# Performance work log

Measured on AMD Instinct MI355X. Metric: run time of the kernel, lower is better.

Reference implementation:

```python
"""Hybrid decoder trunk: RWKV-7 time-mixing layers followed by MLA layers that share one latent K/V (YOCO-style),
each layer wrapped in a Conformer macaron pair of half-step SwiGLU FFNs, pre-RMSNorm, final RMSNorm.

Inputs:  x (BATCH, SEQ, D_MODEL) float32, positions (BATCH, SEQ) int32, plus all learned parameters.
Output:  (BATCH, SEQ, D_MODEL).
"""
import jax, jax.numpy as jnp
from jax import lax

D_MODEL = 1024
BATCH = 8
SEQ = 4096
DEPTH = 2

N_A_LAYERS = DEPTH // 2
N_B_LAYERS = DEPTH - N_A_LAYERS

RWKV_HEAD_SIZE = 64
RWKV_HEADS = D_MODEL // RWKV_HEAD_SIZE
DECAY_LORA = 64
AAA_LORA = 64
GATE_LORA = 128
GN_EPS = 64e-5

MLA_HEADS = 8
QK_NOPE_DIM = 128
QK_ROPE_DIM = 64
V_HEAD_DIM = 128
Q_LORA_RANK = 512
KV_LORA_RANK = 256
ROPE_THETA = 10000.0
Q_BLOCK = 128
MAX_POS_OFFSET = 2048

D_FF = 2816
RMS_EPS = 1e-6


def rmsnorm(x, g):
    xf = x.astype(jnp.float32)
    y = xf * lax.rsqrt(jnp.mean(xf * xf, axis=-1, keepdims=True) + RMS_EPS)
    return (y * g.astype(jnp.float32)).astype(x.dtype)


def swiglu(x, w_gate, w_up, w_down):
    return (jax.nn.silu(x @ w_gate) * (x @ w_up)) @ w_down


def rope_tables(positions):
    inv_freq = ROPE_THETA ** (-jnp.arange(0, QK_ROPE_DIM, 2, dtype=jnp.float32) / QK_ROPE_DIM)
    ang = positions.astype(jnp.float32)[..., None] * inv_freq
    return jnp.cos(ang), jnp.sin(ang)


def apply_rope(x, cos, sin):
    half = x.shape[-1] // 2
    xf = x.astype(jnp.float32)
    x1, x2 = xf[..., :half], xf[..., half:]
    return jnp.concatenate([x1 * cos - x2 * sin, x2 * cos + x1 * sin], axis=-1).astype(x.dtype)


def wkv7_scan(r, decay, k, v, kk, a):
    B, S, H, N = r.shape

    def step(state, inp):
        r_t, w_t, k_t, v_t, kk_t, a_t = inp
        sa = jnp.einsum("bhvk,bhk->bhv", state, kk_t)
        state = (state * w_t[:, :, None, :]
                 - sa[..., None] * (kk_t * a_t)[:, :, None, :]
                 + v_t[..., None] * k_t[:, :, None, :])
        y_t = jnp.einsum("bhvk,bhk->bhv", state, r_t)
        return state, y_t

    xs = tuple(jnp.moveaxis(t, 1, 0) for t in (r, decay, k, v, kk, a))
    state0 = jnp.zeros((B, H, N, N), jnp.float32)
    _, ys = lax.scan(step, state0, xs)
    return jnp.moveaxis(ys, 0, 1)


def rwkv7_time_mix(x, mix, w_r, w_k, w_v, w_o, w0, w1, w2, a0, a1, a2, g1, g2, k_k, k_a, r_k, gn_w, gn_b):
    B, S, D = x.shape
    H, N = RWKV_HEADS, RWKV_HEAD_SIZE
    f32 = jnp.float32
    xx = jnp.pad(x, ((0, 0), (1, 0), (0, 0)))[:, :-1] - x
    xr, xw, xk, xv, xa, xg = (x + xx * mix[i] for i in range(6))
    r = xr @ w_r
    k = xk @ w_k
    v = xv @ w_v
    w_log = -jax.nn.softplus(-(w0 + jnp.tanh(xw @ w1) @ w2).astype(f32)) - 0.5
    decay = jnp.exp(-jnp.exp(w_log))
    a = jax.nn.sigmoid((a0 + (xa @ a1) @ a2).astype(f32))
    g = jax.nn.sigmoid(xg @ g1) @ g2
    kk = (k * k_k).astype(f32).reshape(B, S, H, N)
    kk = kk * lax.rsqrt(jnp.maximum(jnp.sum(kk * kk, axis=-1, keepdims=True), 1e-24))
    k = k.astype(f32) * (1.0 + (a - 1.0) * k_a.astype(f32))
    heads = lambda t: t.astype(f32).reshape(B, S, H, N)
    rh, kh, vh = heads(r), heads(k), heads(v)
    y = wkv7_scan(rh, heads(decay), kh, vh, kk, heads(a))
    mu = jnp.mean(y, axis=-1, keepdims=True)
    var = jnp.mean(jnp.square(y - mu), axis=-1, keepdims=True)
    yn = ((y - mu) * lax.rsqrt(var + GN_EPS)).reshape(B, S, D) * gn_w.astype(f32) + gn_b.astype(f32)
    bonus = jnp.sum(rh * kh * r_k.astype(f32), axis=-1, keepdims=True) * vh
    out = (yn + bonus.reshape(B, S, D)).astype(x.dtype) * g
    return out @ w_o


def mla_shared_kv(h, kv_norm_g, w_dkv, kv_latent_g, w_ukv, cos, sin):
    B, S, _ = h.shape
    ckv = rmsnorm(h, kv_norm_g) @ w_dkv
    c, k_rope = ckv[..., :KV_LORA_RANK], ckv[..., KV_LORA_RANK:]
    c = rmsnorm(c, kv_latent_g)
    kv = (c @ w_ukv).reshape(B, S, MLA_HEADS, QK_NOPE_DIM + V_HEAD_DIM)
    k_nope, v = kv[..., :QK_NOPE_DIM], kv[..., QK_NOPE_DIM:]
    k_rope = apply_rope(k_rope, cos, sin)
    return k_nope, k_rope, v


def mla_attention(x, w_dq, q_latent_g, w_uq, w_o, k_nope, k_rope, v, cos, sin):
    B, S, _ = x.shape
    q = (rmsnorm(x @ w_dq, q_latent_g) @ w_uq).reshape(B, S, MLA_HEADS, QK_NOPE_DIM + QK_ROPE_DIM)
    q_nope = q[..., :QK_NOPE_DIM]
    q_rope = apply_rope(q[..., QK_NOPE_DIM:], cos[:, :, None, :], sin[:, :, None, :])
    scale = (QK_NOPE_DIM + QK_ROPE_DIM) ** -0.5
    outs = []
    for start in range(0, S, Q_BLOCK):
        end = start + Q_BLOCK
        s = (jnp.einsum("bqhd,bkhd->bhqk", q_nope[:, start:end], k_nope[:, :end])
             + jnp.einsum("bqhd,bkd->bhqk", q_rope[:, start:end], k_rope[:, :end]))
        s = s.astype(jnp.float32) * scale
        mask = (start + jnp.arange(Q_BLOCK))[:, None] >= jnp.arange(end)[None, :]
        p = jax.nn.softmax(jnp.where(mask, s, -1e30), axis=-1).astype(v.dtype)
        outs.append(jnp.einsum("bhqk,bkhd->bqhd", p, v[:, :end]))
    o = jnp.concatenate(outs, axis=1).reshape(B, S, MLA_HEADS * V_HEAD_DIM)
    return o @ w_o


def setup_inputs(seed: int = 0) -> dict:
    key = jax.random.key(seed)
    k = jax.random.split(key, 40)
    f32 = jnp.float32
    D, H, N = D_MODEL, RWKV_HEADS, RWKV_HEAD_SIZE
    na, nb = N_A_LAYERS, N_B_LAYERS
    nrm = lambda i, shape, scale: jax.random.normal(k[i], shape, f32) * scale
    x = nrm(0, (BATCH, SEQ, D), 1.0)
    positions = (jnp.arange(SEQ, dtype=jnp.int32)[None, :]
                 + jax.random.randint(k[1], (BATCH, 1), 0, MAX_POS_OFFSET, dtype=jnp.int32))
    return {
        "x": x,
        "positions": positions,
        "norm_g": 1.0 + nrm(2, (DEPTH, 3, D), 0.02),
        "ffn_w_gate": nrm(3, (DEPTH, 2, D, D_FF), D ** -0.5),
        "ffn_w_up": nrm(4, (DEPTH, 2, D, D_FF), D ** -0.5),
        "ffn_w_down": nrm(5, (DEPTH, 2, D_FF, D), D_FF ** -0.5),
        "rwkv_mix": jax.random.uniform(k[6], (na, 6, D), f32),
        "rwkv_w_r": nrm(7, (na, D, D), D ** -0.5),
        "rwkv_w_k": nrm(8, (na, D, D), D ** -0.5),
        "rwkv_w_v": nrm(9, (na, D, D), D ** -0.5),
        "rwkv_w_o": nrm(10, (na, D, D), D ** -0.5),
        "rwkv_w0": jax.random.uniform(k[11], (na, D), f32, -3.0, 0.5),
        "rwkv_w1": nrm(12, (na, D, DECAY_LORA), D ** -0.5),
        "rwkv_w2": nrm(13, (na, DECAY_LORA, D), 0.1 * DECAY_LORA ** -0.5),
        "rwkv_a0": nrm(14, (na, D), 0.1),
        "rwkv_a1": nrm(15, (na, D, AAA_LORA), D ** -0.5),
        "rwkv_a2": nrm(16, (na, AAA_LORA, D), 0.1 * AAA_LORA ** -0.5),
        "rwkv_g1": nrm(17, (na, D, GATE_LORA), D ** -0.5),
        "rwkv_g2": nrm(18, (na, GATE_LORA, D), GATE_LORA ** -0.5),
        "rwkv_k_k": 0.85 + nrm(19, (na, D), 0.05),
        "rwkv_k_a": 1.0 + nrm(20, (na, D), 0.05),
        "rwkv_r_k": nrm(21, (na, H, N), 0.1),
        "rwkv_gn_w": 1.0 + nrm(22, (na, D), 0.02),
        "rwkv_gn_b": nrm(23, (na, D), 0.02),
        "kv_norm_g": 1.0 + nrm(24, (D,), 0.02),
        "mla_w_dkv": nrm(25, (D, KV_LORA_RANK + QK_ROPE_DIM), D ** -0.5),
        "mla_kv_latent_g": 1.0 + nrm(26, (KV_LORA_RANK,), 0.02),
        "mla_w_ukv": nrm(27, (KV_LORA_RANK, MLA_HEADS * (QK_NOPE_DIM + V_HEAD_DIM)), KV_LORA_RANK ** -0.5),
        "mla_w_dq": nrm(28, (nb, D, Q_LORA_RANK), D ** -0.5),
        "mla_q_latent_g": 1.0 + nrm(29, (nb, Q_LORA_RANK), 0.02),
        "mla_w_uq": nrm(30, (nb, Q_LORA_RANK, MLA_HEADS * (QK_NOPE_DIM + QK_ROPE_DIM)), Q_LORA_RANK ** -0.5),
        "mla_w_o": nrm(31, (nb, MLA_HEADS * V_HEAD_DIM, D), (MLA_HEADS * V_HEAD_DIM) ** -0.5),
        "final_norm_g": 1.0 + nrm(32, (D,), 0.02),
    }


def reference(x, positions, norm_g, ffn_w_gate, ffn_w_up, ffn_w_down,
              rwkv_mix, rwkv_w_r, rwkv_w_k, rwkv_w_v, rwkv_w_o, rwkv_w0, rwkv_w1, rwkv_w2,
              rwkv_a0, rwkv_a1, rwkv_a2, rwkv_g1, rwkv_g2, rwkv_k_k, rwkv_k_a, rwkv_r_k,
              rwkv_gn_w, rwkv_gn_b, kv_norm_g, mla_w_dkv, mla_kv_latent_g, mla_w_ukv,
              mla_w_dq, mla_q_latent_g, mla_w_uq, mla_w_o, final_norm_g):
    cos, sin = rope_tables(positions)
    h = x
    shared_kv = None
    for layer in range(DEPTH):
        if layer == N_A_LAYERS:
            shared_kv = mla_shared_kv(h, kv_norm_g, mla_w_dkv, mla_kv_latent_g, mla_w_ukv, cos, sin)
        h = h + 0.5 * swiglu(rmsnorm(h, norm_g[layer, 0]),
                             ffn_w_gate[layer, 0], ffn_w_up[layer, 0], ffn_w_down[layer, 0])
        hn = rmsnorm(h, norm_g[layer, 1])
        if layer < N_A_LAYERS:
            i = layer
            h = h + rwkv7_time_mix(hn, rwkv_mix[i], rwkv_w_r[i], rwkv_w_k[i], rwkv_w_v[i], rwkv_w_o[i],
                                   rwkv_w0[i], rwkv_w1[i], rwkv_w2[i], rwkv_a0[i], rwkv_a1[i], rwkv_a2[i],
                                   rwkv_g1[i], rwkv_g2[i], rwkv_k_k[i], rwkv_k_a[i], rwkv_r_k[i],
                                   rwkv_gn_w[i], rwkv_gn_b[i])
        else:
            j = layer - N_A_LAYERS
            k_nope, k_rope, v = shared_kv
            h = h + mla_attention(hn, mla_w_dq[j], mla_q_latent_g[j], mla_w_uq[j], mla_w_o[j],
                                  k_nope, k_rope, v, cos, sin)
        h = h + 0.5 * swiglu(rmsnorm(h, norm_g[layer, 2]),
                             ffn_w_gate[layer, 1], ffn_w_up[layer, 1], ffn_w_down[layer, 1])
    return rmsnorm(h, final_norm_g)
```

## Files before the change

### kernel.hip

```cpp
#include <hip/hip_runtime.h>
#include <hip/hip_cooperative_groups.h>
#include <cstdio>
#include <cstdint>
namespace cg = cooperative_groups;

#define LAS __attribute__((address_space(3)))
typedef unsigned short bf16_t;
typedef short bf16x8 __attribute__((ext_vector_type(8)));
typedef float f32x4 __attribute__((ext_vector_type(4)));
typedef float f32x16 __attribute__((ext_vector_type(16)));
typedef unsigned u32x4 __attribute__((ext_vector_type(4)));
typedef unsigned u32x2 __attribute__((ext_vector_type(2)));
typedef float f32x2 __attribute__((ext_vector_type(2)));

constexpr int T = 32768, D = 1024, FF = 2816, SEQ = 4096, NB = 8;
constexpr float RMS_EPS = 1e-6f, GN_EPS = 64e-5f;
constexpr float LOG2E = 1.4426950408889634f;
constexpr float QSCALE = 0.07216878364870322f * 1.4426950408889634f;

constexpr size_t MiB = 1u << 20;
constexpr size_t WS_SLOTH = MiB / 2;
constexpr size_t WS_SLOTC = WS_SLOTH + 2 * MiB;
constexpr size_t WS_SLOTQ = WS_SLOTC + MiB / 2;
constexpr size_t WS_W = 4 * MiB;
// ... 367 lines not shown
    __device__ __forceinline__ void operator()(const AccT& acc, const Unit& u, int wr, int wc, int fr, int fq) const {
        const int row0 = u.pm * 256 + wr * 64 + fr;
#pragma unroll
        for (int ai = 0; ai < 2; ++ai)
#pragma unroll
            for (int m = 0; m < 4; ++m) { const int row = row0 + ai * 128 + m * 16;
                const f32x4 s0 = *(const f32x4*)(slotsQ + (size_t)row * 8), s1 = *(const f32x4*)(slotsQ + (size_t)row * 8 + 4);
                const float rs = __builtin_amdgcn_rsqf((sum4(s0) + sum4(s1)) * (1.0f / 512.0f) + RMS_EPS) * QSCALE;
                if (u.pn < 4) {
#pragma unroll
                    for (int bj = 0; bj < 2; ++bj) *(u32x4*)(qn + (size_t)row * D + u.pn * 256 + bj * 128 + wc * 32 + fq * 8) = pack8(acc[ai][bj][m][0] * rs, acc[ai][bj][m][1] * rs);
                } else {
                    const int head = 4 * (u.pn - 4) + wc; f32x4 o1[2], o2[2];
#pragma unroll
                    for (int n = 0; n < 2; ++n) { const f32x4 c = *(const f32x4*)(cosT + (size_t)row * 32 + fq * 8 + n * 4), s = *(const f32x4*)(sinT + (size_t)row * 32 + fq * 8 + n * 4);
                        const f32x4 x1 = acc[ai][0][m][n] * rs, x2 = acc[ai][1][m][n] * rs; o1[n] = x1 * c - x2 * s; o2[n] = x2 * c + x1 * s; }
                    *(u32x4*)(qr + (size_t)row * 512 + head * 64 + fq * 8) = pack8(o1[0], o1[1]);
                    *(u32x4*)(qr + (size_t)row * 512 + head * 64 + 32 + fq * 8) = pack8(o2[0], o2[1]);
                } }
    }
};
struct EpiKnope {
    static constexpr bool PERM = true;
    bf16_t* O; const float* slotsC;
    __device__ __forceinline__ void operator()(const AccT& acc, const Unit& u, int wr, int wc, int fr, int fq) const {
        const int row0 = u.pm * 256 + wr * 64 + fr, col0 = u.pn * 256 + wc * 32 + 8 * fq;
#pragma unroll
        for (int ai = 0; ai < 2; ++ai)
#pragma unroll
            for (int m = 0; m < 4; ++m) { const int row = row0 + ai * 128 + m * 16; const f32x4 s = *(const f32x4*)(slotsC + (size_t)row * 4);
                const float rs = __builtin_amdgcn_rsqf(sum4(s) * (1.0f / 256.0f) + RMS_EPS);
#pragma unroll
                for (int bj = 0; bj < 2; ++bj) *(u32x4*)(O + (size_t)row * D + col0 + bj * 128) = pack8(acc[ai][bj][m][0] * rs, acc[ai][bj][m][1] * rs); }
    }
};
struct EpiVt {
    static constexpr bool PERM = true;
    bf16_t* O; const float* slotsC;
    __device__ __forceinline__ void operator()(const AccT& acc, const Unit& u, int wr, int wc, int fr, int fq) const {
        const int row0 = u.pm * 256 + wr * 64 + fr, col0 = u.pn * 256 + wc * 32 + 8 * fq;
        f32x4 rs[2][2];
#pragma unroll
        for (int bj = 0; bj < 2; ++bj)
#pragma unroll
            for (int n = 0; n < 2; ++n)
#pragma unroll
                for (int i = 0; i < 4; ++i) { const f32x4 s = *(const f32x4*)(slotsC + (size_t)(col0 + bj * 128 + n * 4 + i) * 4); rs[bj][n][i] = __builtin_amdgcn_rsqf(sum4(s) * (1.0f / 256.0f) + RMS_EPS); }
#pragma unroll
        for (int ai = 0; ai < 2; ++ai)
#pragma unroll
            for (int m = 0; m < 4; ++m) { const int row = row0 + ai * 128 + m * 16;
#pragma unroll
                for (int bj = 0; bj < 2; ++bj) *(u32x4*)(O + (size_t)row * T + col0 + bj * 128) = pack8(acc[ai][bj][m][0] * rs[bj][0], acc[ai][bj][m][1] * rs[bj][1]); }
    }
};

struct Args { const float* in[33]; const int* pos; float* out; unsigned char* ws; int ph_lo, ph_hi; };

struct Ctx { LAS unsigned char* lds; int vcu, G, wave; };

__device__ __forceinline__ void tr_item(const float* W, int ldw, int k0, int n0, const float* s1, const float* s2, int ks0, bf16_t* Bt, int ldb, int nd0, int kd0, LAS float* scr, int lane) {
    f32x4 v[8];
#pragma unroll
    for (int i = 0; i < 8; ++i) v[i] = *(const f32x4*)(W + (size_t)(k0 + 8 * i + (lane >> 3)) * ldw + n0 + 4 * (lane & 7));
#pragma unroll
    for (int i = 0; i < 8; ++i) { const int kk = 8 * i + (lane >> 3);
        float sc = s1 ? s1[ks0 + kk] : 1.0f; if (s2) sc -= s2[ks0 + kk];
        LAS float* d = scr + kk * 33 + 4 * (lane & 7);
        d[0] = sc * v[i][0]; d[1] = sc * v[i][1]; d[2] = sc * v[i][2]; d[3] = sc * v[i][3]; }
    asm volatile("s_waitcnt lgkmcnt(0)" ::: "memory");
    const int c = lane & 7;
#pragma unroll
    for (int j = 0; j < 4; ++j) { const int n = (lane >> 3) + 8 * j; const LAS float* s = scr + (8 * c) * 33 + n;
        u32x4 o; o.x = cvt_pk_bf16(s[0 * 33], s[1 * 33]); o.y = cvt_pk_bf16(s[2 * 33], s[3 * 33]); o.z = cvt_pk_bf16(s[4 * 33], s[5 * 33]); o.w = cvt_pk_bf16(s[6 * 33], s[7 * 33]);
        *(u32x4*)(Bt + (size_t)(nd0 + n) * ldb + kd0 + 8 * c) = o; }
    asm volatile("s_waitcnt lgkmcnt(0)" ::: "memory");
}
__device__ __forceinline__ void zero_item(bf16_t* Bt, int ldb, int nd0, int kd0, int lane) {
    const int c = lane & 7;
#pragma unroll
    for (int j = 0; j < 4; ++j) { const int n = (lane >> 3) + 8 * j; *(u32x4*)(Bt + (size_t)(nd0 + n) * ldb + kd0 + 8 * c) = (u32x4){0u, 0u, 0u, 0u}; }
}

__device__ __forceinline__ void p0_prologue(const Ctx& F, const Args& a) {
    unsigned char* ws = a.ws;
    const int tid = fresh_tid(F.wave), lane = tid & 63, wave = __builtin_amdgcn_readfirstlane(tid >> 6);
    LAS float* scr = (LAS float*)(F.lds + wave * 16384);
    const int gw = F.vcu * 8 + wave, NGW = F.G * 8;
    const float* norm_g = a.in[2];
    constexpr int I_UG = 16 * 176, I_UGX = 16 * 16, I_DN = 44 * 32, I_SQ = 16 * 32, I_LD = 32 * 8, I_LU = 4 * 96, I_KN = 4 * 32, I_DQ = 16 * 16, I_UQ = 8 * 48;
    constexpr int NITEMS = 4 * I_UG + I_UGX + 4 * I_DN + 4 * I_SQ + I_LD + I_LU + 2 * I_KN + I_DQ + I_UQ + I_SQ;
    for (int it = gw; it < NITEMS; it += NGW) {
        int r = it;
        if (r < 4 * I_UG) { const int q = r / I_UG; r -= q * I_UG; const int l = q >> 1, s = q & 1; const int kb = r / 176, nb = r % 176, pn = nb >> 3, jb = nb & 7;
            const float* src = (jb < 4 ? a.in[3] : a.in[4]) + (size_t)q * D * FF;
            tr_item(src, FF, 64 * kb, 128 * pn + 32 * (jb & 3), norm_g + (l * 3 + (s ? 2 : 0)) * D, nullptr, 64 * kb, (bf16_t*)(ws + W_UG) + (size_t)q * 6144 * D, D, 32 * nb, 64 * kb, scr, lane); continue; }
        r -= 4 * I_UG;
        if (r < I_UGX) { const int kb = r / 16, nb = r % 16; bf16_t* Bt = (bf16_t*)(ws + W_UG) + (size_t)2 * 6144 * D;
            int sc = -1; if (nb < 8) sc = 32 * nb; else if (nb == 8) sc = 256; else if (nb == 12) sc = 288;
            if (sc >= 0) tr_item(a.in[25], 320, 64 * kb, sc, a.in[24], nullptr, 64 * kb, Bt, D, 5632 + 32 * nb, 64 * kb, scr, lane); else zero_item(Bt, D, 5632 + 32 * nb, 64 * kb, lane); continue; }
        r -= I_UGX;
        if (r < 4 * I_DN) { const int q = r / I_DN; r -= q * I_DN; const int kb = r / 32, nb = r % 32;
            tr_item(a.in[5] + (size_t)q * FF * D, D, 64 * kb, 32 * nb, nullptr, nullptr, 0, (bf16_t*)(ws + W_DN) + (size_t)q * D * FF, FF, 32 * nb, 64 * kb, scr, lane); continue; }
        r -= 4 * I_DN;
        if (r < 4 * I_SQ) { const int q = r / I_SQ; r -= q * I_SQ; const int kb = r / 32, nb = r % 32;
            if (q == 0) { tr_item(a.in[7], D, 64 * kb, 32 * nb, nullptr, nullptr, 0, (bf16_t*)(ws + W_RL), 2048, 32 * nb, 64 * kb, scr, lane); zero_item((bf16_t*)(ws + W_RL), 2048, 32 * nb, 1024 + 64 * kb, lane); }
            else tr_item(a.in[7 + q], D, 64 * kb, 32 * nb, nullptr, nullptr, 0, (bf16_t*)(ws + W_R + (size_t)q * 2 * MiB), D, 32 * nb, 64 * kb, scr, lane);
            continue; }
        r -= 4 * I_SQ;
        if (r < I_LD) { const int kb = r / 8, nb = r % 8; const int kk0 = 64 * (kb & 15); const bool second = kb >= 16;
            const float* src; int ldw, nc, mi; if (nb < 2) { src = a.in[12]; ldw = 64; nc = 32 * nb; mi = 1; } else if (nb < 4) { src = a.in[15]; ldw = 64; nc = 32 * (nb - 2); mi = 4; } else { src = a.in[17]; ldw = 128; nc = 32 * (nb - 4); mi = 5; }
            tr_item(src, ldw, kk0, nc, second ? a.in[6] + mi * D : nullptr, second ? a.in[6] : nullptr, kk0, (bf16_t*)(ws + W_RL), 2048, 1024 + 32 * nb, 64 * kb, scr, lane); continue; }
        r -= I_LD;
        if (r < I_LU) { const int kb = r / 96, nb = r % 96; const int grp = nb / 32, nc = 32 * (nb % 32); bf16_t* Bt = (bf16_t*)(ws + W_LU);
            if (grp == 0) { if (kb == 0) tr_item(a.in[13], D, 0, nc, nullptr, nullptr, 0, Bt, 256, 32 * nb, 0, scr, lane); else zero_item(Bt, 256, 32 * nb, 64 * kb, lane); }
            else if (grp == 1) { if (kb == 1) tr_item(a.in[16], D, 0, nc, nullptr, nullptr, 0, Bt, 256, 32 * nb, 64, scr, lane); else zero_item(Bt, 256, 32 * nb, 64 * kb, lane); }
            else { if (kb >= 2) tr_item(a.in[18], D, 64 * (kb - 2), nc, nullptr, nullptr, 0, Bt, 256, 32 * nb, 64 * kb, scr, lane); else zero_item(Bt, 256, 32 * nb, 64 * kb, lane); }
            continue; }
        r -= I_LU;
        if (r < 2 * I_KN) { const int q = r / I_KN; r -= q * I_KN; const int kb = r / 32, nb = r % 32;
            const int n0 = 32 * nb, sc = (n0 >> 7) * 256 + (n0 & 127) + q * 128;
            tr_item(a.in[27], 2048, 64 * kb, sc, a.in[26], nullptr, 64 * kb, (bf16_t*)(ws + (q ? W_VT : W_KN)), 256, n0, 64 * kb, scr, lane); continue; }
        r -= 2 * I_KN;
        if (r < I_DQ) { const int kb = r / 16, nb = r % 16;
            tr_item(a.in[28], 512, 64 * kb, 32 * nb, norm_g + (1 * 3 + 1) * D, nullptr, 64 * kb, (bf16_t*)(ws + W_DQ), D, 32 * nb, 64 * kb, scr, lane); continue; }
        r -= I_DQ;
        if (r < I_UQ) { const int kb = r / 48, nb = r % 48; int sc;
            if (nb < 32) { const int n0 = 32 * nb; sc = (n0 >> 7) * 192 + (n0 & 127); }
            else { const int t2 = (nb - 32) >> 3, jj = (nb - 32) & 7, half = jj >> 2, hh = jj & 3; sc = (4 * t2 + hh) * 192 + 128 + 32 * half; }
            tr_item(a.in[30], 1536, 64 * kb, sc, a.in[29], nullptr, 64 * kb, (bf16_t*)(ws + W_UQ), 512, 32 * nb, 64 * kb, scr, lane); continue; }
        r -= I_UQ;
        { const int kb = r / 32, nb = r % 32; tr_item(a.in[31], D, 64 * kb, 32 * nb, nullptr, nullptr, 0, (bf16_t*)(ws + W_MO), D, 32 * nb, 64 * kb, scr, lane); }
    }
    const float* x = a.in[0]; bf16_t* hb = (bf16_t*)(ws + A_HB); float* slotsH = (float*)(ws + WS_SLOTH);
    for (int m = gw; m < T; m += NGW) {
        const f32x4* xr = (const f32x4*)(x + (size_t)m * D) + lane; float ss = 0.f;
#pragma unroll
        for (int j = 0; j < 4; ++j) { const f32x4 v = xr[64 * j]; ss += (v[0] * v[0] + v[1] * v[1]) + (v[2] * v[2] + v[3] * v[3]);
            u32x2 w; w.x = cvt_pk_bf16(v[0], v[1]); w.y = cvt_pk_bf16(v[2], v[3]); *((u32x2*)(hb + (size_t)m * D) + lane + 64 * j) = w; }
        ss = wave_sum(ss);
        if (lane < 16) slotsH[(size_t)m * 16 + lane] = lane == 0 ? ss : 0.f;
    }
    float* cosT = (float*)(ws + A_COS); float* sinT = (float*)(ws + A_SIN);
    for (int i = (F.vcu * 512 + tid); i < T * 32; i += F.G * 512) {
        const int tok = i >> 5, j = i & 31;
        const float inv = exp2f(-(float)j * (13.287712379549449f / 32.0f));
        const float ang = (float)a.pos[tok] * inv;
        const double rev = (double)ang * 0.15915494309189535; const float fr = (float)(rev - floor(rev));
        cosT[i] = __builtin_amdgcn_cosf(fr); sinT[i] = __builtin_amdgcn_sinf(fr);
    }
}

__device__ __forceinline__ void p_premix(const Ctx& F, const Args& a) {
    const float* h = a.out; const float* g = a.in[2] + 1 * D; const float* mix = a.in[6];
    bf16_t* X1 = (bf16_t*)(a.ws + A_X1); bf16_t* XK = (bf16_t*)(a.ws + A_XK); bf16_t* XV = (bf16_t*)(a.ws + A_XV);
    const int tid = fresh_tid(F.wave), lane = tid & 63, wave = __builtin_amdgcn_readfirstlane(tid >> 6);
    const int gw = F.vcu * 8 + wave, NGW = F.G * 8;
    for (int ch = gw; ch < T / 16; ch += NGW) {
        const int t0 = ch * 16;
        f32x4 prev[4], gv[4];
#pragma unroll
        for (int j = 0; j < 4; ++j) gv[j] = *((const f32x4*)g + lane + 64 * j);
        if ((t0 & (SEQ - 1)) == 0) {
#pragma unroll
            for (int j = 0; j < 4; ++j) prev[j] = (f32x4){0.f, 0.f, 0.f, 0.f};
        } else {
            float ss = 0.f;
#pragma unroll
            for (int j = 0; j < 4; ++j) { prev[j] = *((const f32x4*)(h + (size_t)(t0 - 1) * D) + lane + 64 * j); ss += (prev[j][0] * prev[j][0] + prev[j][1] * prev[j][1]) + (prev[j][2] * prev[j][2] + prev[j][3] * prev[j][3]); }
            const float rs = __builtin_amdgcn_rsqf(wave_sum(ss) * (1.0f / 1024.0f) + RMS_EPS);
#pragma unroll
            for (int j = 0; j < 4; ++j) prev[j] = prev[j] * rs * gv[j];
        }
        for (int t = t0; t < t0 + 16; ++t) {
            f32x4 cur[4]; float ss = 0.f;
#pragma unroll
            for (int j = 0; j < 4; ++j) { cur[j] = *((const f32x4*)(h + (size_t)t * D) + lane + 64 * j); ss += (cur[j][0] * cur[j][0] + cur[j][1] * cur[j][1]) + (cur[j][2] * cur[j][2] + cur[j][3] * cur[j][3]); }
            const float rs = __builtin_amdgcn_rsqf(wave_sum(ss) * (1.0f / 1024.0f) + RMS_EPS);
#pragma unroll
            for (int j = 0; j < 4; ++j) {
                const f32x4 hn = cur[j] * rs * gv[j]; const f32x4 xx = prev[j] - hn; prev[j] = hn;
                const f32x4 mr = *((const f32x4*)(mix + 0 * D) + lane + 64 * j), mk = *((const f32x4*)(mix + 2 * D) + lane + 64 * j), mv = *((const f32x4*)(mix + 3 * D) + lane + 64 * j);
                const f32x4 xr = hn + xx * mr, xk = hn + xx * mk, xv = hn + xx * mv;
                u32x2 w;
                w.x = cvt_pk_bf16(xr[0], xr[1]); w.y = cvt_pk_bf16(xr[2], xr[3]); *((u32x2*)(X1 + (size_t)t * 2048) + lane + 64 * j) = w;
                w.x = cvt_pk_bf16(xx[0], xx[1]); w.y = cvt_pk_bf16(xx[2], xx[3]); *((u32x2*)(X1 + (size_t)t * 2048 + 1024) + lane + 64 * j) = w;
                w.x = cvt_pk_bf16(xk[0], xk[1]); w.y = cvt_pk_bf16(xk[2], xk[3]); *((u32x2*)(XK + (size_t)t * D) + lane + 64 * j) = w;
                w.x = cvt_pk_bf16(xv[0], xv[1]); w.y = cvt_pk_bf16(xv[2], xv[3]); *((u32x2*)(XV + (size_t)t * D) + lane + 64 * j) = w;
            }
        }
    }
}

constexpr int TC = 32;
__device__ __forceinline__ void p_scan(const Ctx& F, const Args& a) {
    const bf16_t* Rb = (const bf16_t*)(a.ws + A_R); const bf16_t* Kb = (const bf16_t*)(a.ws + A_KK); const bf16_t* Vb = (const bf16_t*)(a.ws + A_VV);
    const bf16_t* Eb = (const bf16_t*)(a.ws + A_E); const bf16_t* Ab = (const bf16_t*)(a.ws + A_AA); bf16_t* Gb = (bf16_t*)(a.ws + A_G);
    const float* k_k = a.in[19]; const float* k_a = a.in[20]; const float* r_k = a.in[21]; const float* gn_w = a.in[22]; const float* gn_b = a.in[23];
    LAS float* sR = (LAS float*)(F.lds); LAS float* sW = sR + TC * 64; LAS float* sK = sW + TC * 64; LAS float* sV = sK + TC * 64;
    LAS float* sKK = sV + TC * 64; LAS float* sKA = sKK + TC * 64; LAS float* sY = sKA + TC * 64; LAS float* sBo = sY + TC * 64;
    const int tid = fresh_tid(F.wave), lane = tid & 63, wave = __builtin_amdgcn_readfirstlane(tid >> 6);
    const int irow = wave * 8 + (lane >> 3), kseg = (lane & 7) * 8;
    const int ptt = tid >> 4, pc = (tid & 15) * 4;
    for (int unit0 = F.vcu; unit0 < 2 * NB * 16; unit0 += F.G) {
        const int unit = unit0 & 127; const bool shadow = unit0 >= 128;
        const int b = unit >> 4, hd = unit & 15; const int cbase = hd * 64;
        float S[8];
#pragma unroll
        for (int j = 0; j < 8; ++j) S[j] = 0.f;
        const f32x4 kkv = *(const f32x4*)(k_k + cbase + pc), kav = *(const f32x4*)(k_a + cbase + pc), rkv = *(const f32x4*)(r_k + cbase + pc);
        const f32x4 gw = *(const f32x4*)(gn_w + cbase + pc), gb = *(const f32x4*)(gn_b + cbase + pc);
        for (int c0 = 0; c0 < SEQ; c0 += TC) {
            const size_t gidx = (size_t)(b * SEQ + c0 + ptt) * D + cbase + pc;
            {
                const f32x4 r = unpack4(*(const u32x2*)(Rb + gidx)), k = unpack4(*(const u32x2*)(Kb + gidx)), v = unpack4(*(const u32x2*)(Vb + gidx));
                const f32x4 e = unpack4(*(const u32x2*)(Eb + gidx)), aa = unpack4(*(const u32x2*)(Ab + gidx));
                f32x4 kk = k * kkv; float ss = (kk[0] * kk[0] + kk[1] * kk[1]) + (kk[2] * kk[2] + kk[3] * kk[3]); ss = red16(ss);
                kk = kk * __builtin_amdgcn_rsqf(fmaxf(ss, 1e-24f));
                const f32x4 kp = k * (1.0f + (aa - 1.0f) * kav);
                const f32x4 rk = r * kp * rkv; const float bo = red16((rk[0] + rk[1]) + (rk[2] + rk[3]));
                f32x4 w;
#pragma unroll
                for (int i = 0; i < 4; ++i) w[i] = __builtin_amdgcn_exp2f(-e[i] * LOG2E);
                const int o = ptt * 64 + pc;
                *(LAS f32x4*)(sR + o) = r; *(LAS f32x4*)(sW + o) = w; *(LAS f32x4*)(sK + o) = kp; *(LAS f32x4*)(sV + o) = v; *(LAS f32x4*)(sKK + o) = kk; *(LAS f32x4*)(sKA + o) = kk * aa;
                if ((tid & 15) == 0) sBo[ptt] = bo;
            }
            __syncthreads();
#pragma unroll 2
            for (int t = 0; t < TC; ++t) {
                const int o = t * 64 + kseg;
                const f32x4 kk0 = *(const LAS f32x4*)(sKK + o), kk1 = *(const LAS f32x4*)(sKK + o + 4);
                const f32x4 w0 = *(const LAS f32x4*)(sW + o), w1 = *(const LAS f32x4*)(sW + o + 4);
                const f32x4 ka0 = *(const LAS f32x4*)(sKA + o), ka1 = *(const LAS f32x4*)(sKA + o + 4);
                const f32x4 kp0 = *(const LAS f32x4*)(sK + o), kp1 = *(const LAS f32x4*)(sK + o + 4);
                const f32x4 r0 = *(const LAS f32x4*)(sR + o), r1 = *(const LAS f32x4*)(sR + o + 4);
                const float vv = sV[t * 64 + irow];
                float sa = ((S[0] * kk0[0] + S[1] * kk0[1]) + (S[2] * kk0[2] + S[3] * kk0[3])) + ((S[4] * kk1[0] + S[5] * kk1[1]) + (S[6] * kk1[2] + S[7] * kk1[3]));
                sa = red8(sa);
#pragma unroll
                for (int j = 0; j < 4; ++j) { S[j] = S[j] * w0[j] + (vv * kp0[j] - sa * ka0[j]); S[4 + j] = S[4 + j] * w1[j] + (vv * kp1[j] - sa * ka1[j]); }
                float y = ((S[0] * r0[0] + S[1] * r0[1]) + (S[2] * r0[2] + S[3] * r0[3])) + ((S[4] * r1[0] + S[5] * r1[1]) + (S[6] * r1[2] + S[7] * r1[3]));
                y = red8(y);
                if ((lane & 7) == 0) sY[t * 64 + irow] = y;
            }
            __syncthreads();
            {
                const int o = ptt * 64 + pc;
                const f32x4 y = *(const LAS f32x4*)(sY + o), v = *(const LAS f32x4*)(sV + o);
                const float mu = red16((y[0] + y[1]) + (y[2] + y[3])) * (1.0f / 64.0f);
                const f32x4 d = y - mu; const float var = red16((d[0] * d[0] + d[1] * d[1]) + (d[2] * d[2] + d[3] * d[3])) * (1.0f / 64.0f);
                const float rs = __builtin_amdgcn_rsqf(var + GN_EPS); const float bo = sBo[ptt];
                const f32x4 gg = unpack4(*(const u32x2*)(Gb + gidx));
                const f32x4 ov = (d * rs * gw + gb + v * bo) * gg;
                u32x2 w; w.x = cvt_pk_bf16(ov[0], ov[1]); w.y = cvt_pk_bf16(ov[2], ov[3]); if (!shadow) *(u32x2*)(Gb + gidx) = w;
            }
            __syncthreads();
        }
    }
}


__device__ __forceinline__ void p_scan2(const Ctx& F, const Args& a) {
    const bf16_t* Rb = (const bf16_t*)(a.ws + A_R); const bf16_t* Kb = (const bf16_t*)(a.ws + A_KK); const bf16_t* Vb = (const bf16_t*)(a.ws + A_VV);
    const bf16_t* Eb = (const bf16_t*)(a.ws + A_E); const bf16_t* Ab = (const bf16_t*)(a.ws + A_AA); bf16_t* Yb = (bf16_t*)(a.ws + A_G); float* Bon = (float*)(a.ws + A_BON);
    const float* k_k = a.in[19]; const float* k_a = a.in[20]; const float* r_k = a.in[21];
    LAS float* sR = (LAS float*)(F.lds); LAS float* sW = sR + TC * 64; LAS float* sK = sW + TC * 64; LAS float* sV = sK + TC * 64;
    LAS float* sKK = sV + TC * 64; LAS float* sKA = sKK + TC * 64; LAS float* sY = sKA + TC * 64;
    const int tid = fresh_tid(F.wave), lane = tid & 63, wave = __builtin_amdgcn_readfirstlane(tid >> 6);
    const int lrow = wave * 8 + (lane >> 3), kseg = (lane & 7) * 8;
    const int ptt = tid >> 4, pc = (tid & 15) * 4;
    for (int unit = F.vcu; unit < 2 * NB * 16; unit += F.G) {
        const int bh = unit >> 1, half = unit & 1, b = bh >> 4, hd = bh & 15, cbase = hd * 64;
        f32x4 S0 = (f32x4){0.f, 0.f, 0.f, 0.f}, S1 = (f32x4){0.f, 0.f, 0.f, 0.f};
        const f32x4 kkv = *(const f32x4*)(k_k + cbase + pc), kav = *(const f32x4*)(k_a + cbase + pc), rkv = *(const f32x4*)(r_k + cbase + pc);
        size_t gidx = (size_t)(b * SEQ + ptt) * D + cbase + pc;
        u32x2 qr = *(const u32x2*)(Rb + gidx), qk = *(const u32x2*)(Kb + gidx), qv = *(const u32x2*)(Vb + gidx), qe = *(const u32x2*)(Eb + gidx), qa = *(const u32x2*)(Ab + gidx);
        for (int c0 = 0; c0 < SEQ; c0 += TC) {
            {
                const f32x4 r = unpack4(qr), k = unpack4(qk), v = unpack4(qv), e = unpack4(qe), aa = unpack4(qa);
                f32x4 kk = k * kkv; float ss = (kk[0] * kk[0] + kk[1] * kk[1]) + (kk[2] * kk[2] + kk[3] * kk[3]); ss = red16(ss);
                kk = kk * __builtin_amdgcn_rsqf(fmaxf(ss, 1e-24f));
                const f32x4 kp = k * (1.0f + (aa - 1.0f) * kav);
                const f32x4 rk = r * kp * rkv; const float bo = red16((rk[0] + rk[1]) + (rk[2] + rk[3]));
                f32x4 w;
#pragma unroll
                for (int i = 0; i < 4; ++i) w[i] = __builtin_amdgcn_exp2f(-e[i] * LOG2E);
                const int o = ptt * 64 + pc;
                *(LAS f32x4*)(sR + o) = r; *(LAS f32x4*)(sW + o) = w; *(LAS f32x4*)(sK + o) = kp; *(LAS f32x4*)(sV + o) = v; *(LAS f32x4*)(sKK + o) = kk; *(LAS f32x4*)(sKA + o) = kk * aa;
                if (half == 0 && (tid & 15) == 0) Bon[(size_t)(b * SEQ + c0 + ptt) * 16 + hd] = bo;
            }
            __syncthreads();
            if (c0 + TC < SEQ) { gidx += (size_t)TC * D;
                qr = *(const u32x2*)(Rb + gidx); qk = *(const u32x2*)(Kb + gidx); qv = *(const u32x2*)(Vb + gidx); qe = *(const u32x2*)(Eb + gidx); qa = *(const u32x2*)(Ab + gidx); }
            if (wave < 4) {
#define SCAN_LD(P, tt) { const int o_ = (tt) * 64 + kseg; \
                kk0##P = *(const LAS f32x4*)(sKK + o_); kk1##P = *(const LAS f32x4*)(sKK + o_ + 4); w0##P = *(const LAS f32x4*)(sW + o_); w1##P = *(const LAS f32x4*)(sW + o_ + 4); \
                ka0##P = *(const LAS f32x4*)(sKA + o_); ka1##P = *(const LAS f32x4*)(sKA + o_ + 4); kp0##P = *(const LAS f32x4*)(sK + o_); kp1##P = *(const LAS f32x4*)(sK + o_ + 4); \
                r0##P = *(const LAS f32x4*)(sR + o_); r1##P = *(const LAS f32x4*)(sR + o_ + 4); vv##P = sV[(tt) * 64 + half * 32 + lrow]; }
#define SCAN_STEP(P, tt) { f32x4 p4 = S0 * kk0##P; p4 = S1 * kk1##P + p4; const float sa = red8((p4[0] + p4[1]) + (p4[2] + p4[3])); \
                S0 = S0 * w0##P + (kp0##P * vv##P - ka0##P * sa); S1 = S1 * w1##P + (kp1##P * vv##P - ka1##P * sa); \
                f32x4 y4 = S0 * r0##P; y4 = S1 * r1##P + y4; sY[(tt) * 256 + tid] = (y4[0] + y4[1]) + (y4[2] + y4[3]); }
                f32x4 kk0A, kk1A, w0A, w1A, ka0A, ka1A, kp0A, kp1A, r0A, r1A; float vvA;
                f32x4 kk0B, kk1B, w0B, w1B, ka0B, ka1B, kp0B, kp1B, r0B, r1B; float vvB;
                SCAN_LD(A, 0)
#pragma unroll 2
                for (int t = 0; t < TC; t += 2) {
                    SCAN_LD(B, t + 1)
                    SCAN_STEP(A, t)
                    SCAN_LD(A, (t + 2 < TC) ? t + 2 : t)
                    SCAN_STEP(B, t + 1)
                }
#undef SCAN_LD
#undef SCAN_STEP
            }
            __syncthreads();
            {
                const int tok = tid >> 4, r2 = (tid & 15) * 2;
                const LAS f32x4* q = (const LAS f32x4*)(sY + tok * 256 + r2 * 8);
                const f32x4 s0 = q[0] + q[1], s1 = q[2] + q[3];
                *(unsigned*)(Yb + (size_t)(b * SEQ + c0 + tok) * D + cbase + half * 32 + r2) = cvt_pk_bf16((s0[0] + s0[1]) + (s0[2] + s0[3]), (s1[0] + s1[1]) + (s1[2] + s1[3]));
            }
        }
        __syncthreads();
    }
}
__device__ __forceinline__ void p_post(const Ctx& F, const Args& a) {
    bf16_t* Yb = (bf16_t*)(a.ws + A_G); const bf16_t* Vb = (const bf16_t*)(a.ws + A_VV); const bf16_t* Gg = (const bf16_t*)(a.ws + A_E); const float* Bon = (const float*)(a.ws + A_BON);
    const float* gn_w = a.in[22]; const float* gn_b = a.in[23];
    const int tid = fresh_tid(F.wave), grp = tid >> 4, gl = tid & 15;
    for (int item = F.vcu * 32 + grp; item < T * 16; item += F.G * 32) {
        const int tok = item >> 4, hd = item & 15; const size_t idx = (size_t)tok * D + hd * 64 + 4 * gl;
        const f32x4 y = unpack4(*(const u32x2*)(Yb + idx)), v = unpack4(*(const u32x2*)(Vb + idx)), g = unpack4(*(const u32x2*)(Gg + idx));
        const float bo = Bon[(size_t)tok * 16 + hd];
        const f32x4 gw = *(const f32x4*)(gn_w + hd * 64 + 4 * gl), gb = *(const f32x4*)(gn_b + hd * 64 + 4 * gl);
        const float mu = red16((y[0] + y[1]) + (y[2] + y[3])) * (1.0f / 64.0f);
        const f32x4 d = y - mu; const float var = red16((d[0] * d[0] + d[1] * d[1]) + (d[2] * d[2] + d[3] * d[3])) * (1.0f / 64.0f);
        const float rs = __builtin_amdgcn_rsqf(var + GN_EPS);
        const f32x4 ov = (d * rs * gw + gb + v * bo) * g;
        u32x2 w; w.x = cvt_pk_bf16(ov[0], ov[1]); w.y = cvt_pk_bf16(ov[2], ov[3]); *(u32x2*)(Yb + idx) = w;
    }
}

constexpr int KROW = 400, VROW = 144, KBUF = 64 * KROW, VBUF = 128 * VROW, ABUF = KBUF + VBUF;
__device__ __forceinline__ void attn_unit(LAS unsigned char* lds, const bf16_t* qn, const bf16_t* qr, const bf16_t* kn, const bf16_t* kr, const bf16_t* vt, bf16_t* o_out, int b, int h, int qb, int wave_s) {
    const int tid = fresh_tid(wave_s), lane = tid & 63, wid = __builtin_amdgcn_readfirstlane(tid >> 6), r32 = lane & 31, hi = lane >> 5;
    const int tok0 = b * SEQ, q0 = qb * 256 + wid * 32;
    bf16x8 qf[12];
    { const size_t tq = (size_t)(tok0 + q0 + r32);
#pragma unroll
      for (int d = 0; d < 8; ++d) qf[d] = *(const bf16x8*)(qn + tq * D + h * 128 + d * 16 + hi * 8);
#pragma unroll
      for (int d = 0; d < 4; ++d) qf[8 + d] = *(const bf16x8*)(qr + tq * 512 + h * 64 + d * 16 + hi * 8); }
    const int NT = (qb + 1) * 4;
    const int kkey0 = tid >> 4, kch0 = tid & 15;
    const int rkey = tid >> 3, rch = tid & 7;
    const int vrow0 = tid >> 3, vch = tid & 7;
    const bf16_t* gk0 = kn + (size_t)(tok0 + kkey0) * D + h * 128 + kch0 * 8;
    const bf16_t* gk1 = gk0 + (size_t)32 * D;
    const bf16_t* gr = kr + (size_t)(tok0 + rkey) * 64 + rch * 8;
    const bf16_t* gv0 = vt + (size_t)(h * 128 + vrow0) * T + tok0 + vch * 8;
    const bf16_t* gv1 = gv0 + (size_t)64 * T;
    const int lk0 = kkey0 * KROW + kch0 * 16, lk1 = lk0 + 32 * KROW, lr = rkey * KROW + 256 + rch * 16, lv0 = KBUF + vrow0 * VROW + vch * 16, lv1 = lv0 + 64 * VROW;
    const int pr = (r32 & 0x13) | ((r32 & 4) << 1) | ((r32 & 8) >> 1);
    const int kfo = pr * KROW + hi * 16, vfo = KBUF + r32 * VROW + hi * 16;
    u32x4 ld0, ld1, ld2, ld3, ld4;
    ld0 = *(const u32x4*)gk0; ld1 = *(const u32x4*)gk1; ld2 = *(const u32x4*)gr; ld3 = *(const u32x4*)gv0; ld4 = *(const u32x4*)gv1;
    __syncthreads();
    *(LAS u32x4*)(lds + lk0) = ld0; *(LAS u32x4*)(lds + lk1) = ld1; *(LAS u32x4*)(lds + lr) = ld2; *(LAS u32x4*)(lds + lv0) = ld3; *(LAS u32x4*)(lds + lv1) = ld4;
    __syncthreads();
    float mrun = -1e30f, lrun = 0.f;
    f32x16 o[4];
#pragma unroll
    for (int d = 0; d < 4; ++d) o[d] = f32x16{};
    for (int t = 0; t < NT; ++t) {
        const int cb = (t & 1) * ABUF, nb = ((t + 1) & 1) * ABUF;
        const bool more = (t + 1 < NT);
        if (more) { const size_t ko = (size_t)(t + 1) * 64 * D, ro = (size_t)(t + 1) * 64 * 64, vo = (size_t)(t + 1) * 64;
            ld0 = *(const u32x4*)(gk0 + ko); ld1 = *(const u32x4*)(gk1 + ko); ld2 = *(const u32x4*)(gr + ro); ld3 = *(const u32x4*)(gv0 + vo); ld4 = *(const u32x4*)(gv1 + vo); }
        if (64 * t <= q0 + 31) {
            f32x16 s0 = f32x16{}, s1 = f32x16{};
            __builtin_amdgcn_s_setprio(1);
#pragma unroll
            for (int d = 0; d < 12; ++d) {
                const bf16x8 k0 = *(const LAS bf16x8*)(lds + cb + kfo + d * 32), k1 = *(const LAS bf16x8*)(lds + cb + kfo + 32 * KROW + d * 32);
                s0 = __builtin_amdgcn_mfma_f32_32x32x16_bf16(k0, qf[d], s0, 0, 0, 0);
                s1 = __builtin_amdgcn_mfma_f32_32x32x16_bf16(k1, qf[d], s1, 0, 0, 0);
            }
            __builtin_amdgcn_s_setprio(0);
            if (64 * t + 63 > q0) {
                const int qi = q0 + r32, kb0 = 64 * t + 8 * hi;
#pragma unroll
                for (int r = 0; r < 16; ++r) { const int key = kb0 + 16 * (r >> 3) + (r & 7); if (key > qi) s0[r] = -1e30f; if (key + 32 > qi) s1[r] = -1e30f; }
            }
            float mx = fmaxf(fmaxf(s0[0], s1[0]), s0[1]);
#pragma unroll
            for (int r = 1; r < 16; ++r) mx = fmaxf(fmaxf(mx, s1[r]), (r < 15) ? s0[r + 1] : s1[r]);
            { auto rr = __builtin_amdgcn_permlane32_swap(__float_as_uint(mx), __float_as_uint(mx), false, false); mx = fmaxf(__uint_as_float(rr[0]), __uint_as_float(rr[1])); }
            if (__any(mx - mrun > 8.0f)) {
                const float mnew = fmaxf(mrun, mx); const float alpha = __builtin_amdgcn_exp2f(mrun - mnew); mrun = mnew; lrun *= alpha;
#pragma unroll
                for (int d = 0; d < 4; ++d) o[d] = o[d] * alpha;
            }
            float ps = 0.f;
#pragma unroll
            for (int r = 0; r < 16; ++r) { s0[r] = __builtin_amdgcn_exp2f(s0[r] - mrun); s1[r] = __builtin_amdgcn_exp2f(s1[r] - mrun); ps += s0[r] + s1[r]; }
// ... 239 lines not shown
```

Measured before the change: 4.452 ms.

## Overlap later-layer weight transposes with the RWKV scan using idle waves

The weight-transpose prologue is split into a mode-0 set (weights needed by the first layer) that still runs up front, and a mode-1 set (second-layer FFN, MLA and late weights) that is deferred. Waves 4-7, which sit idle during the serial WKV scan, now process mode-1 transpose items between chunk syncs, and finish any leftovers after the scan loop. This shortens the serial prologue by hiding transpose work behind the latency-bound scan. The cost is extra LDS scratch at a fixed offset and possible contention with the scan waves for memory bandwidth and issue slots. The stride of 1024 assumes a particular grid size; if the grid differs, items could be skipped or done twice.

```diff
diff --git a/kernel.hip b/kernel.hip
--- a/kernel.hip
+++ b/kernel.hip
@@ -473,56 +473,58 @@
     for (int j = 0; j < 4; ++j) { const int n = (lane >> 3) + 8 * j; *(u32x4*)(Bt + (size_t)(nd0 + n) * ldb + kd0 + 8 * c) = (u32x4){0u, 0u, 0u, 0u}; }
 }
 
+constexpr int I_UG = 16 * 176, I_UGX = 16 * 16, I_DN = 44 * 32, I_SQ = 16 * 32, I_LD = 32 * 8, I_LU = 4 * 96, I_KN = 4 * 32, I_DQ = 16 * 16, I_UQ = 8 * 48;
+constexpr int NITEMS = 4 * I_UG + I_UGX + 4 * I_DN + 4 * I_SQ + I_LD + I_LU + 2 * I_KN + I_DQ + I_UQ + I_SQ;
+__device__ __forceinline__ void p0_item(const Args& a, int it, int mode, LAS float* scr, int lane) {
+    unsigned char* ws = a.ws; const float* norm_g = a.in[2];
+    int r = it;
+        if (r < 4 * I_UG) { const int q = r / I_UG; r -= q * I_UG; if ((q >= 1) != (mode == 1)) return; const int l = q >> 1, s = q & 1; const int kb = r / 176, nb = r % 176, pn = nb >> 3, jb = nb & 7;
+            const float* src = (jb < 4 ? a.in[3] : a.in[4]) + (size_t)q * D * FF;
+            tr_item(src, FF, 64 * kb, 128 * pn + 32 * (jb & 3), norm_g + (l * 3 + (s ? 2 : 0)) * D, nullptr, 64 * kb, (bf16_t*)(ws + W_UG) + (size_t)q * 6144 * D, D, 32 * nb, 64 * kb, scr, lane); return; }
+        r -= 4 * I_UG;
+        if (r < I_UGX) { if (mode != 1) return; const int kb = r / 16, nb = r % 16; bf16_t* Bt = (bf16_t*)(ws + W_UG) + (size_t)2 * 6144 * D;
+            int sc = -1; if (nb < 8) sc = 32 * nb; else if (nb == 8) sc = 256; else if (nb == 12) sc = 288;
+            if (sc >= 0) tr_item(a.in[25], 320, 64 * kb, sc, a.in[24], nullptr, 64 * kb, Bt, D, 5632 + 32 * nb, 64 * kb, scr, lane); else zero_item(Bt, D, 5632 + 32 * nb, 64 * kb, lane); return; }
+        r -= I_UGX;
+        if (r < 4 * I_DN) { const int q = r / I_DN; r -= q * I_DN; if ((q >= 1) != (mode == 1)) return; const int kb = r / 32, nb = r % 32;
+            tr_item(a.in[5] + (size_t)q * FF * D, D, 64 * kb, 32 * nb, nullptr, nullptr, 0, (bf16_t*)(ws + W_DN) + (size_t)q * D * FF, FF, 32 * nb, 64 * kb, scr, lane); return; }
+        r -= 4 * I_DN;
+        if (r < 4 * I_SQ) { const int q = r / I_SQ; r -= q * I_SQ; if ((q == 3) != (mode == 1)) return; const int kb = r / 32, nb = r % 32;
+            if (q == 0) { tr_item(a.in[7], D, 64 * kb, 32 * nb, nullptr, nullptr, 0, (bf16_t*)(ws + W_RL), 2048, 32 * nb, 64 * kb, scr, lane); zero_item((bf16_t*)(ws + W_RL), 2048, 32 * nb, 1024 + 64 * kb, lane); }
+            else tr_item(a.in[7 + q], D, 64 * kb, 32 * nb, nullptr, nullptr, 0, (bf16_t*)(ws + W_R + (size_t)q * 2 * MiB), D, 32 * nb, 64 * kb, scr, lane);
+            return; }
+        r -= 4 * I_SQ;
+        if (r < I_LD) { if (mode != 0) return; const int kb = r / 8, nb = r % 8; const int kk0 = 64 * (kb & 15); const bool second = kb >= 16;
+            const float* src; int ldw, nc, mi; if (nb < 2) { src = a.in[12]; ldw = 64; nc = 32 * nb; mi = 1; } else if (nb < 4) { src = a.in[15]; ldw = 64; nc = 32 * (nb - 2); mi = 4; } else { src = a.in[17]; ldw = 128; nc = 32 * (nb - 4); mi = 5; }
+            tr_item(src, ldw, kk0, nc, second ? a.in[6] + mi * D : nullptr, second ? a.in[6] : nullptr, kk0, (bf16_t*)(ws + W_RL), 2048, 1024 + 32 * nb, 64 * kb, scr, lane); return; }
+        r -= I_LD;
+        if (r < I_LU) { if (mode != 0) return; const int kb = r / 96, nb = r % 96; const int grp = nb / 32, nc = 32 * (nb % 32); bf16_t* Bt = (bf16_t*)(ws + W_LU);
+            if (grp == 0) { if (kb == 0) tr_item(a.in[13], D, 0, nc, nullptr, nullptr, 0, Bt, 256, 32 * nb, 0, scr, lane); else zero_item(Bt, 256, 32 * nb, 64 * kb, lane); }
+            else if (grp == 1) { if (kb == 1) tr_item(a.in[16], D, 0, nc, nullptr, nullptr, 0, Bt, 256, 32 * nb, 64, scr, lane); else zero_item(Bt, 256, 32 * nb, 64 * kb, lane); }
+            else { if (kb >= 2) tr_item(a.in[18], D, 64 * (kb - 2), nc, nullptr, nullptr, 0, Bt, 256, 32 * nb, 64 * kb, scr, lane); else zero_item(Bt, 256, 32 * nb, 64 * kb, lane); }
+            return; }
+        r -= I_LU;
+        if (r < 2 * I_KN) { if (mode != 1) return; const int q = r / I_KN; r -= q * I_KN; const int kb = r / 32, nb = r % 32;
+            const int n0 = 32 * nb, sc = (n0 >> 7) * 256 + (n0 & 127) + q * 128;
+            tr_item(a.in[27], 2048, 64 * kb, sc, a.in[26], nullptr, 64 * kb, (bf16_t*)(ws + (q ? W_VT : W_KN)), 256, n0, 64 * kb, scr, lane); return; }
+        r -= 2 * I_KN;
+        if (r < I_DQ) { if (mode != 1) return; const int kb = r / 16, nb = r % 16;
+            tr_item(a.in[28], 512, 64 * kb, 32 * nb, norm_g + (1 * 3 + 1) * D, nullptr, 64 * kb, (bf16_t*)(ws + W_DQ), D, 32 * nb, 64 * kb, scr, lane); return; }
+        r -= I_DQ;
+        if (r < I_UQ) { if (mode != 1) return; const int kb = r / 48, nb = r % 48; int sc;
+            if (nb < 32) { const int n0 = 32 * nb; sc = (n0 >> 7) * 192 + (n0 & 127); }
+            else { const int t2 = (nb - 32) >> 3, jj = (nb - 32) & 7, half = jj >> 2, hh = jj & 3; sc = (4 * t2 + hh) * 192 + 128 + 32 * half; }
+            tr_item(a.in[30], 1536, 64 * kb, sc, a.in[29], nullptr, 64 * kb, (bf16_t*)(ws + W_UQ), 512, 32 * nb, 64 * kb, scr, lane); return; }
+        r -= I_UQ;
+        { if (mode != 1) return; const int kb = r / 32, nb = r % 32; tr_item(a.in[31], D, 64 * kb, 32 * nb, nullptr, nullptr, 0, (bf16_t*)(ws + W_MO), D, 32 * nb, 64 * kb, scr, lane); }
+}
 __device__ __forceinline__ void p0_prologue(const Ctx& F, const Args& a) {
     unsigned char* ws = a.ws;
     const int tid = fresh_tid(F.wave), lane = tid & 63, wave = __builtin_amdgcn_readfirstlane(tid >> 6);
     LAS float* scr = (LAS float*)(F.lds + wave * 16384);
     const int gw = F.vcu * 8 + wave, NGW = F.G * 8;
     const float* norm_g = a.in[2];
-    constexpr int I_UG = 16 * 176, I_UGX = 16 * 16, I_DN = 44 * 32, I_SQ = 16 * 32, I_LD = 32 * 8, I_LU = 4 * 96, I_KN = 4 * 32, I_DQ = 16 * 16, I_UQ = 8 * 48;
-    constexpr int NITEMS = 4 * I_UG + I_UGX + 4 * I_DN + 4 * I_SQ + I_LD + I_LU + 2 * I_KN + I_DQ + I_UQ + I_SQ;
-    for (int it = gw; it < NITEMS; it += NGW) {
-        int r = it;
-        if (r < 4 * I_UG) { const int q = r / I_UG; r -= q * I_UG; const int l = q >> 1, s = q & 1; const int kb = r / 176, nb = r % 176, pn = nb >> 3, jb = nb & 7;
-            const float* src = (jb < 4 ? a.in[3] : a.in[4]) + (size_t)q * D * FF;
-            tr_item(src, FF, 64 * kb, 128 * pn + 32 * (jb & 3), norm_g + (l * 3 + (s ? 2 : 0)) * D, nullptr, 64 * kb, (bf16_t*)(ws + W_UG) + (size_t)q * 6144 * D, D, 32 * nb, 64 * kb, scr, lane); continue; }
-        r -= 4 * I_UG;
-        if (r < I_UGX) { const int kb = r / 16, nb = r % 16; bf16_t* Bt = (bf16_t*)(ws + W_UG) + (size_t)2 * 6144 * D;
-            int sc = -1; if (nb < 8) sc = 32 * nb; else if (nb == 8) sc = 256; else if (nb == 12) sc = 288;
-            if (sc >= 0) tr_item(a.in[25], 320, 64 * kb, sc, a.in[24], nullptr, 64 * kb, Bt, D, 5632 + 32 * nb, 64 * kb, scr, lane); else zero_item(Bt, D, 5632 + 32 * nb, 64 * kb, lane); continue; }
-        r -= I_UGX;
-        if (r < 4 * I_DN) { const int q = r / I_DN; r -= q * I_DN; const int kb = r / 32, nb = r % 32;
-            tr_item(a.in[5] + (size_t)q * FF * D, D, 64 * kb, 32 * nb, nullptr, nullptr, 0, (bf16_t*)(ws + W_DN) + (size_t)q * D * FF, FF, 32 * nb, 64 * kb, scr, lane); continue; }
-        r -= 4 * I_DN;
-        if (r < 4 * I_SQ) { const int q = r / I_SQ; r -= q * I_SQ; const int kb = r / 32, nb = r % 32;
-            if (q == 0) { tr_item(a.in[7], D, 64 * kb, 32 * nb, nullptr, nullptr, 0, (bf16_t*)(ws + W_RL), 2048, 32 * nb, 64 * kb, scr, lane); zero_item((bf16_t*)(ws + W_RL), 2048, 32 * nb, 1024 + 64 * kb, lane); }
-            else tr_item(a.in[7 + q], D, 64 * kb, 32 * nb, nullptr, nullptr, 0, (bf16_t*)(ws + W_R + (size_t)q * 2 * MiB), D, 32 * nb, 64 * kb, scr, lane);
-            continue; }
-        r -= 4 * I_SQ;
-        if (r < I_LD) { const int kb = r / 8, nb = r % 8; const int kk0 = 64 * (kb & 15); const bool second = kb >= 16;
-            const float* src; int ldw, nc, mi; if (nb < 2) { src = a.in[12]; ldw = 64; nc = 32 * nb; mi = 1; } else if (nb < 4) { src = a.in[15]; ldw = 64; nc = 32 * (nb - 2); mi = 4; } else { src = a.in[17]; ldw = 128; nc = 32 * (nb - 4); mi = 5; }
-            tr_item(src, ldw, kk0, nc, second ? a.in[6] + mi * D : nullptr, second ? a.in[6] : nullptr, kk0, (bf16_t*)(ws + W_RL), 2048, 1024 + 32 * nb, 64 * kb, scr, lane); continue; }
-        r -= I_LD;
-        if (r < I_LU) { const int kb = r / 96, nb = r % 96; const int grp = nb / 32, nc = 32 * (nb % 32); bf16_t* Bt = (bf16_t*)(ws + W_LU);
-            if (grp == 0) { if (kb == 0) tr_item(a.in[13], D, 0, nc, nullptr, nullptr, 0, Bt, 256, 32 * nb, 0, scr, lane); else zero_item(Bt, 256, 32 * nb, 64 * kb, lane); }
-            else if (grp == 1) { if (kb == 1) tr_item(a.in[16], D, 0, nc, nullptr, nullptr, 0, Bt, 256, 32 * nb, 64, scr, lane); else zero_item(Bt, 256, 32 * nb, 64 * kb, lane); }
-            else { if (kb >= 2) tr_item(a.in[18], D, 64 * (kb - 2), nc, nullptr, nullptr, 0, Bt, 256, 32 * nb, 64 * kb, scr, lane); else zero_item(Bt, 256, 32 * nb, 64 * kb, lane); }
-            continue; }
-        r -= I_LU;
-        if (r < 2 * I_KN) { const int q = r / I_KN; r -= q * I_KN; const int kb = r / 32, nb = r % 32;
-            const int n0 = 32 * nb, sc = (n0 >> 7) * 256 + (n0 & 127) + q * 128;
-            tr_item(a.in[27], 2048, 64 * kb, sc, a.in[26], nullptr, 64 * kb, (bf16_t*)(ws + (q ? W_VT : W_KN)), 256, n0, 64 * kb, scr, lane); continue; }
-        r -= 2 * I_KN;
-        if (r < I_DQ) { const int kb = r / 16, nb = r % 16;
-            tr_item(a.in[28], 512, 64 * kb, 32 * nb, norm_g + (1 * 3 + 1) * D, nullptr, 64 * kb, (bf16_t*)(ws + W_DQ), D, 32 * nb, 64 * kb, scr, lane); continue; }
-        r -= I_DQ;
-        if (r < I_UQ) { const int kb = r / 48, nb = r % 48; int sc;
-            if (nb < 32) { const int n0 = 32 * nb; sc = (n0 >> 7) * 192 + (n0 & 127); }
-            else { const int t2 = (nb - 32) >> 3, jj = (nb - 32) & 7, half = jj >> 2, hh = jj & 3; sc = (4 * t2 + hh) * 192 + 128 + 32 * half; }
-            tr_item(a.in[30], 1536, 64 * kb, sc, a.in[29], nullptr, 64 * kb, (bf16_t*)(ws + W_UQ), 512, 32 * nb, 64 * kb, scr, lane); continue; }
-        r -= I_UQ;
-        { const int kb = r / 32, nb = r % 32; tr_item(a.in[31], D, 64 * kb, 32 * nb, nullptr, nullptr, 0, (bf16_t*)(ws + W_MO), D, 32 * nb, 64 * kb, scr, lane); }
-    }
+    for (int it = gw; it < NITEMS; it += NGW) p0_item(a, it, 0, scr, lane);
     const float* x = a.in[0]; bf16_t* hb = (bf16_t*)(ws + A_HB); float* slotsH = (float*)(ws + WS_SLOTH);
     for (int m = gw; m < T; m += NGW) {
         const f32x4* xr = (const f32x4*)(x + (size_t)m * D) + lane; float ss = 0.f;
@@ -664,6 +666,7 @@
     for (int unit = F.vcu; unit < 2 * NB * 16; unit += F.G) {
         const int bh = unit >> 1, half = unit & 1, b = bh >> 4, hd = bh & 15, cbase = hd * 64;
         f32x4 S0 = (f32x4){0.f, 0.f, 0.f, 0.f}, S1 = (f32x4){0.f, 0.f, 0.f, 0.f};
+        int hit = F.vcu * 4 + (wave & 3); LAS float* hscr = (LAS float*)(F.lds + 81920 + (wave & 3) * 8704);
         const f32x4 kkv = *(const f32x4*)(k_k + cbase + pc), kav = *(const f32x4*)(k_a + cbase + pc), rkv = *(const f32x4*)(r_k + cbase + pc);
         size_t gidx = (size_t)(b * SEQ + ptt) * D + cbase + pc;
         u32x2 qr = *(const u32x2*)(Rb + gidx), qk = *(const u32x2*)(Kb + gidx), qv = *(const u32x2*)(Vb + gidx), qe = *(const u32x2*)(Eb + gidx), qa = *(const u32x2*)(Ab + gidx);
@@ -684,6 +687,9 @@
             __syncthreads();
             if (c0 + TC < SEQ) { gidx += (size_t)TC * D;
                 qr = *(const u32x2*)(Rb + gidx); qk = *(const u32x2*)(Kb + gidx); qv = *(const u32x2*)(Vb + gidx); qe = *(const u32x2*)(Eb + gidx); qa = *(const u32x2*)(Ab + gidx); }
+            if (wave >= 4) {
+                if (hit < NITEMS) { p0_item(a, hit, 1, hscr, lane); hit += 1024; }
+            }
             if (wave < 4) {
 #define SCAN_LD(P, tt) { const int o_ = (tt) * 64 + kseg; \
                 kk0##P = *(const LAS f32x4*)(sKK + o_); kk1##P = *(const LAS f32x4*)(sKK + o_ + 4); w0##P = *(const LAS f32x4*)(sW + o_); w1##P = *(const LAS f32x4*)(sW + o_ + 4); \
@@ -713,6 +719,7 @@
                 *(unsigned*)(Yb + (size_t)(b * SEQ + c0 + tok) * D + cbase + half * 32 + r2) = cvt_pk_bf16((s0[0] + s0[1]) + (s0[2] + s0[3]), (s1[0] + s1[1]) + (s1[2] + s1[3]));
             }
         }
+        if (wave >= 4) { while (hit < NITEMS) { p0_item(a, hit, 1, hscr, lane); hit += 1024; } }
         __syncthreads();
     }
 }
```

Measured after the change: 4.386 ms. Within noise of the previous version (-1.5%).
